# Kernel tuning notes

Hardware: AMD Instinct MI355X
Metric: run time of the kernel (lower is better)

## Reference

```python
import math
import jax
import jax.numpy as jnp
from jax import lax

D_MODEL = 1024
BATCH = 32
SEQ = 2048
DEPTH = 2
DEC_BATCH = 32
DEC_SEQ = 64
PAST_LEN = 4096

CHUNK = 64
N_A = DEPTH // 2
N_B = DEPTH - N_A
GROUP = 16
N_GROUPS = D_MODEL // GROUP
P_STATE = 64
HEAD_DIM = 64
V_DIM = 2 * HEAD_DIM
N_HEADS = D_MODEL // V_DIM
D_FF = ((8 * D_MODEL // 3 + 127) // 128) * 128
ROPE_THETA = 10000.0
Q_BLOCK = 128
ALPHA = (2 * DEPTH) ** 0.25
BETA = (8 * DEPTH) ** -0.25
LN_EPS = 1e-5
RMS_EPS = 1e-5


def layer_norm(x, g, b):
    xf = x.astype(jnp.float32)
    mu = jnp.mean(xf, axis=-1, keepdims=True)
    var = jnp.mean(jnp.square(xf - mu), axis=-1, keepdims=True)
    return ((xf - mu) * lax.rsqrt(var + LN_EPS) * g + b).astype(x.dtype)


def swiglu(x, w_in, w_out):
    a, gate = jnp.split(x @ w_in, 2, axis=-1)
    return (jax.nn.silu(a) * gate) @ w_out


def rope(x, pos):
    half = HEAD_DIM // 2
    inv = ROPE_THETA ** (-jnp.arange(half, dtype=jnp.float32) / half)
    ang = pos.astype(jnp.float32)[:, None] * inv[None, :]
    cos = jnp.cos(ang)[:, None, :]
    sin = jnp.sin(ang)[:, None, :]
    xf = x.astype(jnp.float32)
    x1, x2 = xf[..., :half], xf[..., half:]
    return jnp.concatenate([x1 * cos - x2 * sin, x1 * sin + x2 * cos], axis=-1).astype(x.dtype)


def s5_discretise(a_re, a_im, log_dt, b_re, b_im):
    f32 = jnp.float32
    lam_re = jnp.minimum(a_re.astype(f32), -1e-4)
    lam_im = a_im.astype(f32)
    dt = jnp.exp(log_dt.astype(f32))[:, None]
    mag = jnp.exp(lam_re * dt)
    lb_re = mag * jnp.cos(lam_im * dt)
    lb_im = mag * jnp.sin(lam_im * dt)
    den = lam_re * lam_re + lam_im * lam_im
    n_re = lb_re - 1.0
    c_re = (n_re * lam_re + lb_im * lam_im) / den
    c_im = (lb_im * lam_re - n_re * lam_im) / den
    b_re = b_re.astype(f32)
    b_im = b_im.astype(f32)
    bb_re = c_re[..., None] * b_re - c_im[..., None] * b_im
    bb_im = c_re[..., None] * b_im + c_im[..., None] * b_re
    return lb_re, lb_im, bb_re, bb_im


def complex_affine_combine(e1, e2):
    a1r, a1i, b1r, b1i = e1
    a2r, a2i, b2r, b2i = e2
    return (a2r * a1r - a2i * a1i,
            a2r * a1i + a2i * a1r,
            a2r * b1r - a2i * b1i + b2r,
            a2r * b1i + a2i * b1r + b2i)


def s5_mixer(x, h0_re, h0_im, a_re, a_im, log_dt, b_re, b_im, c_re, c_im, d_skip, w_glu):
    B, L, _ = x.shape
    f32 = jnp.float32
    lb_re, lb_im, bb_re, bb_im = s5_discretise(a_re, a_im, log_dt, b_re, b_im)
    c_re = c_re.astype(f32)
    c_im = c_im.astype(f32)
    blk = min(CHUNK, L)
    n_blk = L // blk
    u = x.astype(f32)
    u_blocks = u.reshape(B, n_blk, blk, N_GROUPS, GROUP).transpose(1, 0, 2, 3, 4)

    def block_step(carry, u_blk):
        h_re, h_im = carry
        bu_re = jnp.einsum('gpc,btgc->btgp', bb_re, u_blk)
        bu_im = jnp.einsum('gpc,btgc->btgp', bb_im, u_blk)
        bu_re = bu_re.at[:, 0].add(lb_re * h_re - lb_im * h_im)
        bu_im = bu_im.at[:, 0].add(lb_re * h_im + lb_im * h_re)
        a_r = jnp.broadcast_to(lb_re, bu_re.shape)
        a_i = jnp.broadcast_to(lb_im, bu_im.shape)
        _, _, hs_re, hs_im = lax.associative_scan(complex_affine_combine, (a_r, a_i, bu_re, bu_im), axis=1)
        y_blk = jnp.einsum('gcp,btgp->btgc', c_re, hs_re) - jnp.einsum('gcp,btgp->btgc', c_im, hs_im)
        return (hs_re[:, -1], hs_im[:, -1]), y_blk

    (h_re, h_im), y = lax.scan(block_step, (h0_re.astype(f32), h0_im.astype(f32)), u_blocks)
    y = y.transpose(1, 0, 2, 3, 4).reshape(B, L, D_MODEL) + d_skip.astype(f32) * u
    z = jax.nn.gelu(y).astype(x.dtype)
    out, gate = jnp.split(z @ w_glu, 2, axis=-1)
    return out * jax.nn.sigmoid(gate), h_re, h_im


def shared_kv(h, pos, w_kv):
    B, L, _ = h.shape
    k, v = jnp.split(h @ w_kv, 2, axis=-1)
    k = rope(k.reshape(B, L, 2 * N_HEADS, HEAD_DIM), pos).reshape(B, L, N_HEADS, 2, HEAD_DIM)
    return k, v.reshape(B, L, N_HEADS, V_DIM)


def diff_attend(q, q_pos, segments, lam):
    scale = HEAD_DIM ** -0.5
    scores = []
    for k, _, k_pos in segments:
        s = jnp.einsum('bqhmd,bkhmd->bhmqk', q, k).astype(jnp.float32) * scale
        visible = (k_pos[None, :] // CHUNK) <= (q_pos[:, None] // CHUNK)
        scores.append(jnp.where(visible, s, -1e30))
    p = jax.nn.softmax(jnp.concatenate(scores, axis=-1), axis=-1)
    p = p[:, :, 0] - lam * p[:, :, 1]
    out = 0.0
    start = 0
    for k, v, _ in segments:
        n = k.shape[1]
        out = out + jnp.einsum('bhqk,bkhe->bqhe', p[..., start:start + n].astype(v.dtype), v)
        start += n
    return out


def diff_attention(x, pos, k_sh, v_sh, k_past, v_past, pos_past, w_q, lam_vec, subln_g, w_o, layer_idx):
    B, L, _ = x.shape
    q = rope((x @ w_q).reshape(B, L, 2 * N_HEADS, HEAD_DIM), pos).reshape(B, L, N_HEADS, 2, HEAD_DIM)
    lam_init = 0.8 - 0.6 * math.exp(-0.3 * layer_idx)
    lv = lam_vec.astype(jnp.float32)
    lam = jnp.exp(jnp.sum(lv[0] * lv[1])) - jnp.exp(jnp.sum(lv[2] * lv[3])) + lam_init
    segments = [(k_sh, v_sh, pos)]
    if k_past is not None:
        segments = [(k_past, v_past, pos_past)] + segments
    if L <= Q_BLOCK:
        o = diff_attend(q, pos, segments, lam)
    else:
        n_qb = L // Q_BLOCK
        q_blocks = q.reshape(B, n_qb, Q_BLOCK, N_HEADS, 2, HEAD_DIM).transpose(1, 0, 2, 3, 4, 5)
        pos_blocks = pos.reshape(n_qb, Q_BLOCK)
        o = lax.map(lambda qp: diff_attend(qp[0], qp[1], segments, lam), (q_blocks, pos_blocks))
        o = o.transpose(1, 0, 2, 3, 4).reshape(B, L, N_HEADS, V_DIM)
    of = o.astype(jnp.float32)
    of = of * lax.rsqrt(jnp.mean(of * of, axis=-1, keepdims=True) + RMS_EPS) * subln_g * (1.0 - lam_init)
    return of.astype(x.dtype).reshape(B, L, D_MODEL) @ w_o


def run_trunk(x, pos, h0_re, h0_im, k_past, v_past, pos_past, w):
    new_re, new_im = [], []
    k_sh = v_sh = None
    for l in range(DEPTH):
        if l == N_A:
            k_sh, v_sh = shared_kv(x, pos, w['attn_w_kv'])
        g, b = w['ln_g'][l], w['ln_b'][l]
        x = layer_norm(ALPHA * x + 0.5 * swiglu(x, w['ffn_w_in'][l, 0], w['ffn_w_out'][l, 0]), g[0], b[0])
        if l < N_A:
            y, hr, hi = s5_mixer(x, h0_re[l], h0_im[l], w['ssm_a_re'][l], w['ssm_a_im'][l], w['ssm_log_dt'][l],
                                 w['ssm_b_re'][l], w['ssm_b_im'][l], w['ssm_c_re'][l], w['ssm_c_im'][l],
                                 w['ssm_d'][l], w['ssm_w_glu'][l])
            new_re.append(hr)
            new_im.append(hi)
        else:
            j = l - N_A
            y = diff_attention(x, pos, k_sh, v_sh, k_past, v_past, pos_past, w['attn_w_q'][j], w['attn_lam'][j],
                               w['attn_subln_g'][j], w['attn_w_o'][j], l)
        x = layer_norm(ALPHA * x + y, g[1], b[1])
        x = layer_norm(ALPHA * x + 0.5 * swiglu(x, w['ffn_w_in'][l, 1], w['ffn_w_out'][l, 1]), g[2], b[2])
    return x, jnp.stack(new_re), jnp.stack(new_im), k_sh, v_sh


def setup_inputs(seed: int = 0) -> dict:
    key = jax.random.key(seed)
    ks = jax.random.split(key, 24)
    f32 = jnp.float32

    def nrm(k, shape, s):
        return jax.random.normal(k, shape, f32) * s

    D = D_MODEL
    x_prompt = nrm(ks[0], (BATCH, SEQ, D), 1.0)
    x_sample = nrm(ks[1], (DEC_BATCH, DEC_SEQ, D), 1.0)
    cache_k = nrm(ks[2], (DEC_BATCH, PAST_LEN, N_HEADS, 2, HEAD_DIM), 1.0)
    cache_v = nrm(ks[3], (DEC_BATCH, PAST_LEN, N_HEADS, V_DIM), 1.0)
    state_ssm_re = nrm(ks[4], (N_A, DEC_BATCH, N_GROUPS, P_STATE), 0.1)
    state_ssm_im = nrm(ks[5], (N_A, DEC_BATCH, N_GROUPS, P_STATE), 0.1)
    ln_g = 1.0 + nrm(ks[6], (DEPTH, 3, D), 0.01)
    ln_b = nrm(ks[7], (DEPTH, 3, D), 0.01)
    ffn_w_in = nrm(ks[8], (DEPTH, 2, D, 2 * D_FF), D ** -0.5)
    ffn_w_out = nrm(ks[9], (DEPTH, 2, D_FF, D), (D_FF ** -0.5) * BETA)
    ssm_a_re = -0.5 + nrm(ks[10], (N_A, N_GROUPS, P_STATE), 0.01)
    ssm_a_im = math.pi * jnp.arange(P_STATE, dtype=f32) + nrm(ks[11], (N_A, N_GROUPS, P_STATE), 0.01)
    ssm_log_dt = jax.random.uniform(ks[12], (N_A, N_GROUPS), f32, math.log(1e-3), math.log(1e-1))
    ssm_b_re = nrm(ks[13], (N_A, N_GROUPS, P_STATE, GROUP), (2 * GROUP) ** -0.5)
    ssm_b_im = nrm(ks[14], (N_A, N_GROUPS, P_STATE, GROUP), (2 * GROUP) ** -0.5)
    ssm_c_re = nrm(ks[15], (N_A, N_GROUPS, GROUP, P_STATE), P_STATE ** -0.5)
    ssm_c_im = nrm(ks[16], (N_A, N_GROUPS, GROUP, P_STATE), P_STATE ** -0.5)
    ssm_d = nrm(ks[17], (N_A, D), 1.0)
    glu_scale = jnp.concatenate([jnp.full((D,), BETA, f32), jnp.ones((D,), f32)])
    ssm_w_glu = nrm(ks[18], (N_A, D, 2 * D), D ** -0.5) * glu_scale
    attn_w_q = nrm(ks[19], (N_B, D, D), D ** -0.5)
    kv_scale = jnp.concatenate([jnp.ones((D,), f32), jnp.full((D,), BETA, f32)])
    attn_w_kv = nrm(ks[20], (D, 2 * D), D ** -0.5) * kv_scale
    attn_lam = nrm(ks[21], (N_B, 4, HEAD_DIM), 0.1)
    attn_subln_g = 1.0 + nrm(ks[22], (N_B, V_DIM), 0.01)
    attn_w_o = nrm(ks[23], (N_B, D, D), (D ** -0.5) * BETA)
    return {'x_prompt': x_prompt, 'x_sample': x_sample, 'cache_k': cache_k, 'cache_v': cache_v,
            'state_ssm_re': state_ssm_re, 'state_ssm_im': state_ssm_im,
            'ln_g': ln_g, 'ln_b': ln_b, 'ffn_w_in': ffn_w_in, 'ffn_w_out': ffn_w_out,
            'ssm_a_re': ssm_a_re, 'ssm_a_im': ssm_a_im, 'ssm_log_dt': ssm_log_dt,
            'ssm_b_re': ssm_b_re, 'ssm_b_im': ssm_b_im, 'ssm_c_re': ssm_c_re, 'ssm_c_im': ssm_c_im,
            'ssm_d': ssm_d, 'ssm_w_glu': ssm_w_glu,
            'attn_w_q': attn_w_q, 'attn_w_kv': attn_w_kv, 'attn_lam': attn_lam,
            'attn_subln_g': attn_subln_g, 'attn_w_o': attn_w_o}


def reference(x_prompt, x_sample, cache_k, cache_v, state_ssm_re, state_ssm_im,
              ln_g, ln_b, ffn_w_in, ffn_w_out,
              ssm_a_re, ssm_a_im, ssm_log_dt, ssm_b_re, ssm_b_im, ssm_c_re, ssm_c_im, ssm_d, ssm_w_glu,
              attn_w_q, attn_w_kv, attn_lam, attn_subln_g, attn_w_o):
    w = {'ln_g': ln_g, 'ln_b': ln_b, 'ffn_w_in': ffn_w_in, 'ffn_w_out': ffn_w_out,
         'ssm_a_re': ssm_a_re, 'ssm_a_im': ssm_a_im, 'ssm_log_dt': ssm_log_dt,
         'ssm_b_re': ssm_b_re, 'ssm_b_im': ssm_b_im, 'ssm_c_re': ssm_c_re, 'ssm_c_im': ssm_c_im,
         'ssm_d': ssm_d, 'ssm_w_glu': ssm_w_glu,
         'attn_w_q': attn_w_q, 'attn_w_kv': attn_w_kv, 'attn_lam': attn_lam,
         'attn_subln_g': attn_subln_g, 'attn_w_o': attn_w_o}
    b_p, l_p, _ = x_prompt.shape
    pos_p = jnp.arange(l_p, dtype=jnp.int32)
# ... rest of the reference not shown
```

## Files before the change

kernel.hip:

```cpp
#include <hip/hip_runtime.h>
#include <hip/hip_bf16.h>
#include <cstdio>
#include <cstdint>
#include <cmath>
#ifndef MK_ONE_LAUNCH
#define MK_ONE_LAUNCH 1
#endif
namespace pg8 {
#define PG8_LAS __attribute__((address_space(3)))
typedef unsigned short bf16_t;
typedef short bf16x8 __attribute__((ext_vector_type(8)));
typedef float f32x4 __attribute__((ext_vector_type(4)));
typedef unsigned u32x4 __attribute__((ext_vector_type(4)));
constexpr int BM = 256, BK = 64, HALF = 128, HTB = HALF * BK * 2  , STAGE_BYTES = 8 * HTB, NXCD = 8, WGM = 8;

__host__ __device__ __forceinline__ int lds_byte(int r, int c) { const int st = (r >> 4) * 2 + (c >> 5), rr = r & 15, cc = c & 31, ob = rr * 64 + cc * 2; return st * 1024 + (ob ^ (((ob >> 9) & 1) << 5)); }
__host__ __device__ __forceinline__ void stage_rc(int b, int& R, int& C) { const int st = b / 1024, sb = b % 1024, swz = sb ^ (((sb >> 9) & 1) << 5); R = (st >> 1) * 16 + swz / 64; C = (st & 1) * 32 + (swz % 64) / 2; }
__host__ __device__ __forceinline__ int perm32(int rho) { const int n = rho >> 4, i = rho & 15; return 8 * (i >> 2) + 4 * n + (i & 3); }

struct Unit { int pm, pn; };
struct Gemm { const bf16_t* A; const bf16_t* Bt; int M, N, K; };

struct StaticOrder {
    int nM, nN, nwg, G, c;
// ... 314 lines not shown
  kf[0]=*(const __attribute__((address_space(3))) bf16x8*)(kp);      kf[1]=*(const __attribute__((address_space(3))) bf16x8*)(kp+512);
  kf[2]=*(const __attribute__((address_space(3))) bf16x8*)(kp+2048); kf[3]=*(const __attribute__((address_space(3))) bf16x8*)(kp+2560);
  kf[4]=*(const __attribute__((address_space(3))) bf16x8*)(kp+4096); kf[5]=*(const __attribute__((address_space(3))) bf16x8*)(kp+4608);
  kf[6]=*(const __attribute__((address_space(3))) bf16x8*)(kp+6144); kf[7]=*(const __attribute__((address_space(3))) bf16x8*)(kp+6656);
}
__device__ __forceinline__ void kload2(bf16x8*kf,lds_cptr kp,int j){ kf[2*j]=*(const __attribute__((address_space(3))) bf16x8*)(kp+j*2048); kf[2*j+1]=*(const __attribute__((address_space(3))) bf16x8*)(kp+j*2048+512); }
__device__ __forceinline__ s16x4 vtr(lds_cptr p){ return __builtin_bit_cast(s16x4,__builtin_amdgcn_ds_read_tr16_b64_v4i16((__attribute__((address_space(3))) v4i16_t*)p)); }
__device__ __forceinline__ float rowmax(const f32x16&p0,const f32x16&p1){
  float a=max3f(p0[0],p0[1],p1[0]),b=max3f(p0[2],p0[3],p1[1]);a=max3f(a,p1[2],p1[3]);
  #pragma unroll
  for(int r=4;r<16;r+=4){a=max3f(a,p0[r],p0[r+1]);b=max3f(b,p0[r+2],p0[r+3]);a=max3f(a,p1[r],p1[r+1]);b=max3f(b,p1[r+2],p1[r+3]);}
  const float m=max2f(a,b);
  auto rr=__builtin_amdgcn_permlane32_swap(__float_as_uint(m),__float_as_uint(m),false,false);
  return max2f(__uint_as_float(rr[0]),__uint_as_float(rr[1]));
}
__device__ __forceinline__ void pv(f32x16*o,int vb,bf16x8 pa0,bf16x8 pa1,bf16x8 pa2,bf16x8 pa3){
  #pragma unroll
  for(int d0=0;d0<2;++d0){s16x4 lo[4],hi[4];
    #pragma unroll
    for(int ks=0;ks<4;++ks){
      asm volatile("ds_read_b64_tr_b16 %0,%1 offset:%c2":"=&v"(lo[ks]):"v"(vb),"i"(d0*4096+ks*1024):"memory");
      asm volatile("ds_read_b64_tr_b16 %0,%1 offset:%c2":"=&v"(hi[ks]):"v"(vb),"i"(d0*4096+ks*1024+512):"memory");}
    asm volatile("s_waitcnt lgkmcnt(0)":::"memory");SBAR();
    #define PK(k) (bf16x8){lo[k][0],lo[k][1],lo[k][2],lo[k][3],hi[k][0],hi[k][1],hi[k][2],hi[k][3]}
    o[d0]=__builtin_amdgcn_mfma_f32_32x32x16_bf16(pa0,PK(0),o[d0],0,0,0);
    o[d0]=__builtin_amdgcn_mfma_f32_32x32x16_bf16(pa1,PK(1),o[d0],0,0,0);
    o[d0]=__builtin_amdgcn_mfma_f32_32x32x16_bf16(pa2,PK(2),o[d0],0,0,0);
    o[d0]=__builtin_amdgcn_mfma_f32_32x32x16_bf16(pa3,PK(3),o[d0],0,0,0);
    #undef PK
  }
}

#ifndef ATTN_STORE16
#define ATTN_STORE16(p,v) (*(u32x4*)(p)=(v))
#endif
template<int THRL> __device__ __forceinline__ void attn_unit(const bf16*Qw,const bf16*__restrict__ Kh,const bf16*__restrict__ Vh,bf16*Ow,int NTr,char*shm){
  const int tid=threadIdx.x,lane=tid&63,r32=lane&31,hi=lane>>5; const int wid=__builtin_amdgcn_readfirstlane(tid>>6);
  const int wm=wid>>2, wv=(wid>>1)&1;
  const unsigned lds0=(unsigned)(uintptr_t)shm;
  float*wsf=(float*)(shm+LDS_WS)+wid*64;
  const char*Kb=uni64(Kh); const char*Vb=uni64(Vh);
  const unsigned kvoff=(unsigned)((lane*DM+wid*8)*2);
  const unsigned vvoff=(unsigned)(((16*(wid&3)+(lane>>2))*DM+(wid>>2)*32+(lane&3)*8)*2);
  const unsigned kdst=lds0+LDS_K+wid*1024, vdst=lds0+LDS_V+wid*1024;
  const int NT=(NTr<=4)?4:((NTr+1)&~1); const int tmax=NTr-1;
  #define TCL(t) (((t)<tmax)?(t):tmax)
  #define DMA_K(t,slot) do{ const char*b_=Kb+(long)TCL(t)*(KVBLK*DM*2); glds16s(b_,kvoff,(unsigned)__builtin_amdgcn_readfirstlane(kdst+(slot))); glds16s(b_+128,kvoff,(unsigned)__builtin_amdgcn_readfirstlane(kdst+SLOTB+(slot))); }while(0)
  #define DMA_V(t,slot) do{ const char*b_=Vb+(long)TCL(t)*(KVBLK*DM*2); glds16s(b_,vvoff,(unsigned)__builtin_amdgcn_readfirstlane(vdst+(slot))); glds16s(b_+128,vvoff,(unsigned)__builtin_amdgcn_readfirstlane(vdst+SLOTB+(slot))); }while(0)
  const int vb0=(int)(lds0+LDS_V)+wv*SLOTB+((lane>>4)&1)*32+(lane&3)*8+(4*hi+((lane&15)>>2))*64;
  const char*Kbase=shm+LDS_K+wm*SLOTB; bf16x8 kf[8];
  const lds_cptr shm3=(lds_cptr)shm; const lds_cptr kp0=shm3+LDS_K+wm*SLOTB+hi*1024+r32*16; const lds_cptr vp0=shm3+LDS_V+wv*SLOTB+((lane>>4)&1)*32+(lane&3)*8+(4*hi+((lane&15)>>2))*64;
  DMA_K(0,0);DMA_V(0,0);DMA_K(1,RSLOT);
  bf16x8 qr[4];
  #pragma unroll
  for(int d0=0;d0<4;++d0)qr[d0]=*reinterpret_cast<const bf16x8*>(&Qw[(long)r32*DM+d0*16+hi*8]);
  float mhat=0.f,l_reg=0.f;f32x16 o[2];o[0]=f32x16{};o[1]=f32x16{};f32x16 negm; _Pragma("unroll") for(int r_=0;r_<16;++r_){ float z_; asm volatile("v_mov_b32 %0, 0":"=v"(z_)); negm[r_]=z_; }
  #define CMASK(P0,P1,t) do{ if((t)>=NTr){ _Pragma("unroll") for(int r_=0;r_<16;++r_){P0[r_]=-INFINITY;P1[r_]=-INFINITY;} } }while(0)
  bool resc=false;
  #define START(P0,P1) do{ const float rm=rowmax(P0,P1); resc=false; \
    { const float dl=rm; mhat=fadd_s(mhat,dl); \
      _Pragma("unroll") for(int r=0;r<16;++r){P0[r]=fsub_s(P0[r],dl);P1[r]=fsub_s(P1[r],dl);} \
      _Pragma("unroll") for(int r=0;r<16;++r)negm[r]=-mhat; asm volatile("":"+v"(negm)); } \
    _Pragma("unroll") for(int r=0;r<16;++r)P0[r]=__builtin_amdgcn_exp2f(P0[r]); }while(0)
  #define RESC() do{ if(resc){ asm volatile("s_waitcnt lgkmcnt(0)":::"memory"); \
      _Pragma("unroll") for(int d_=0;d_<2;++d_) _Pragma("unroll") for(int r=0;r<16;++r)o[d_][r]*=wsf[crow(r,hi)]; } }while(0)
  f32x16 pA0,pA1,pB0,pB1;
  int sl_prev=0,sl_cur=0,sl_next=RSLOT;
  #define ROT() do{sl_prev=sl_cur;sl_cur=sl_next;sl_next=(sl_next==(NSLOT-1)*RSLOT)?0:sl_next+RSLOT;}while(0)
  DMA_K(2,2*RSLOT);
  WAIT_BAR(6);
  qkt(pA0,pA1,Kbase,qr,negm,r32,hi);asm volatile("s_nop 15\n\ts_nop 7":"+v"(pA0),"+v"(pA1));
  START(pA0,pA1);
  _Pragma("unroll") for(int r=0;r<16;++r)pA1[r]=__builtin_amdgcn_exp2f(pA1[r]);
  WAIT_BAR(0);
  DMA_K(3,0);DMA_V(1,RSLOT);
  ROT();
  kload8(kf,kp0+sl_cur);
  WAIT_BAR(4);
  s16x4 vlo[8],vhi[8]; u32x4 pw0,pw1,pw2,pw3;
  #define PKW(P,B) cvtpk_s(P[B],P[B+1])
  #define PAF(k) __builtin_bit_cast(bf16x8,pw##k)
  #define VFR(i) (bf16x8){vlo[i][0],vlo[i][1],vlo[i][2],vlo[i][3],vhi[i][0],vhi[i][1],vhi[i][2],vhi[i][3]}
  #define PIN(x) asm volatile("":"+v"(x))
  #define MX3(a,b,c) __builtin_fmaxf(__builtin_fmaxf((a),(b)),(c))
  #define GAPA(MF,A0,A1,A2,A3,W0,W1,PW) do{ MF; sacc+=A0; sacc+=A1; sacc+=A2; sacc+=A3; PIN(sacc); W0; W1; PIN(PW); SBAR(); }while(0)
  #define EX(v) __builtin_amdgcn_exp2f(v)
  #define GAPB(MF,X,B) do{ MF; X[B]=EX(X[B]); X[B+1]=EX(X[B+1]); X[B+2]=EX(X[B+2]); X[B+3]=EX(X[B+3]); PIN(X); SBAR(); }while(0)
  #define VRD(i) do{ vlo[i]=vtr(vp_+(((i)>>2)*4096+((i)&3)*1024)); vhi[i]=vtr(vp_+(((i)>>2)*4096+((i)&3)*1024+512)); }while(0)
  #define KRD(G,j) do{ if(G){ kload2(kf,kp0+sl_next,j); SBAR(); } }while(0)
  #define STEP(C0,C1,P0,P1,t,GK,GV,GL) do{ SBAR(); \
    const lds_cptr vp_=vp0+sl_prev; \
    VRD(0); SBAR(); float sacc=(P0[0]+P0[1]); \
    GAPA(C0=__builtin_amdgcn_mfma_f32_32x32x16_bf16(kf[0],qr[0],negm,0,0,0), P0[2],P0[3],P0[4],P0[5],     pw0[0]=PKW(P0,0), pw0[1]=PKW(P0,2), pw0); \
    VRD(4); SBAR(); GAPA(C1=__builtin_amdgcn_mfma_f32_32x32x16_bf16(kf[1],qr[0],negm,0,0,0), P0[6],P0[7],P0[8],P0[9],     pw0[2]=PKW(P0,4), pw0[3]=PKW(P0,6), pw0); \
    VRD(1); SBAR(); GAPA(C0=__builtin_amdgcn_mfma_f32_32x32x16_bf16(kf[2],qr[1],C0,0,0,0),   P0[10],P0[11],P0[12],P0[13], pw1[0]=PKW(P0,8), pw1[1]=PKW(P0,10), pw1); \
    VRD(5); SBAR(); GAPA(C1=__builtin_amdgcn_mfma_f32_32x32x16_bf16(kf[3],qr[1],C1,0,0,0),   P0[14],P0[15],P1[0],P1[1],   pw1[2]=PKW(P0,12),pw1[3]=PKW(P0,14), pw1); \
    VRD(2); SBAR(); GAPA(C0=__builtin_amdgcn_mfma_f32_32x32x16_bf16(kf[4],qr[2],C0,0,0,0),   P1[2],P1[3],P1[4],P1[5],     pw2[0]=PKW(P1,0), pw2[1]=PKW(P1,2), pw2); \
    VRD(6); SBAR(); GAPA(C1=__builtin_amdgcn_mfma_f32_32x32x16_bf16(kf[5],qr[2],C1,0,0,0),   P1[6],P1[7],P1[8],P1[9],     pw2[2]=PKW(P1,4), pw2[3]=PKW(P1,6), pw2); \
    VRD(3); SBAR(); GAPA(C0=__builtin_amdgcn_mfma_f32_32x32x16_bf16(kf[6],qr[3],C0,0,0,0),   P1[10],P1[11],P1[12],P1[13], pw3[0]=PKW(P1,8), pw3[1]=PKW(P1,10), pw3); \
    VRD(7); SBAR(); GAPA(C1=__builtin_amdgcn_mfma_f32_32x32x16_bf16(kf[7],qr[3],C1,0,0,0),   P1[14],P1[15],0.f,0.f,       pw3[2]=PKW(P1,12),pw3[3]=PKW(P1,14), pw3); \
    l_reg+=sacc; \
    if(GK){DMA_K((t)+3,sl_cur);} if(GV){DMA_V((t)+1,sl_next);} \
    CMASK(C0,C1,t); \
    { float a=MX3(C0[0],C0[1],C1[0]),b=MX3(C0[2],C0[3],C1[1]); a=MX3(a,C1[2],C1[3]); \
      _Pragma("unroll") for(int r=4;r<16;r+=4){a=MX3(a,C0[r],C0[r+1]);b=MX3(b,C0[r+2],C0[r+3]);a=MX3(a,C1[r],C1[r+1]);b=MX3(b,C1[r+2],C1[r+3]);} \
      float rm=__builtin_fmaxf(a,b); { auto rr=__builtin_amdgcn_permlane32_swap(__float_as_uint(rm),__float_as_uint(rm),false,false); rm=__builtin_fmaxf(__uint_as_float(rr[0]),__uint_as_float(rr[1])); } \
      resc=false; \
      if(__builtin_expect(__any(rm>(float)THRL),0)){ const float dl=__builtin_fmaxf(rm,0.f); mhat+=dl; \
// ... 2 lines not shown
        const float f=__builtin_amdgcn_exp2f(-dl); l_reg*=f; if(hi==0)wsf[r32]=f; resc=true; } } \
    SBAR(); \
    GAPB(o[0]=__builtin_amdgcn_mfma_f32_32x32x16_bf16(PAF(0),VFR(0),o[0],0,0,0), C0,0); \
    GAPB(o[1]=__builtin_amdgcn_mfma_f32_32x32x16_bf16(PAF(0),VFR(4),o[1],0,0,0), C0,4); \
    KRD(GL,0); GAPB(o[0]=__builtin_amdgcn_mfma_f32_32x32x16_bf16(PAF(1),VFR(1),o[0],0,0,0), C0,8); \
    KRD(GL,1); GAPB(o[1]=__builtin_amdgcn_mfma_f32_32x32x16_bf16(PAF(1),VFR(5),o[1],0,0,0), C0,12); \
    KRD(GL,2); GAPB(o[0]=__builtin_amdgcn_mfma_f32_32x32x16_bf16(PAF(2),VFR(2),o[0],0,0,0), C1,0); \
    KRD(GL,3); GAPB(o[1]=__builtin_amdgcn_mfma_f32_32x32x16_bf16(PAF(2),VFR(6),o[1],0,0,0), C1,4); \
    GAPB(o[0]=__builtin_amdgcn_mfma_f32_32x32x16_bf16(PAF(3),VFR(3),o[0],0,0,0), C1,8); \
    GAPB(o[1]=__builtin_amdgcn_mfma_f32_32x32x16_bf16(PAF(3),VFR(7),o[1],0,0,0), C1,12); \
    }while(0)
  int t=1;
  #undef CMASK
  #define CMASK(P0,P1,t) do{}while(0)
  for(;t+5<NT;t+=2){
    STEP(pB0,pB1,pA0,pA1,t,true,true,true);     WAIT_BAR(4); RESC(); ROT();
    STEP(pA0,pA1,pB0,pB1,t+1,true,true,true);   WAIT_BAR(4); RESC(); ROT();
  }
  #undef CMASK
  #define CMASK(P0,P1,t) do{ if((t)>=NTr){ _Pragma("unroll") for(int r_=0;r_<16;++r_){P0[r_]=-INFINITY;P1[r_]=-INFINITY;} } }while(0)
  #define ENDW(tt) do{ if((tt)+3<NT){WAIT_BAR(4);} else if((tt)+2<NT){WAIT_BAR(2);} else {WAIT_BAR(0);} }while(0)
  for(;t+1<NT;t+=2){
    STEP(pB0,pB1,pA0,pA1,t,(t+3<NT),(t+1<NT),(t+1<NT));       ENDW(t);   RESC(); ROT();
    STEP(pA0,pA1,pB0,pB1,t+1,(t+4<NT),(t+2<NT),(t+2<NT));     ENDW(t+1); RESC(); ROT();
  }
  STEP(pB0,pB1,pA0,pA1,NT-1,false,false,false); RESC();
  { float sacc=pB0[0]+pB0[1]; _Pragma("unroll") for(int r=2;r<16;++r)sacc+=pB0[r]; _Pragma("unroll") for(int r=0;r<16;++r)sacc+=pB1[r]; l_reg+=sacc;
    pw0=(u32x4){PKW(pB0,0),PKW(pB0,2),PKW(pB0,4),PKW(pB0,6)};pw1=(u32x4){PKW(pB0,8),PKW(pB0,10),PKW(pB0,12),PKW(pB0,14)};pw2=(u32x4){PKW(pB1,0),PKW(pB1,2),PKW(pB1,4),PKW(pB1,6)};pw3=(u32x4){PKW(pB1,8),PKW(pB1,10),PKW(pB1,12),PKW(pB1,14)};
    SBAR(); pv(o,vb0+sl_cur,PAF(0),PAF(1),PAF(2),PAF(3)); }
  #undef PKW
  #undef PAF
  #undef VFR
  #undef PIN
  #undef MX3
  #undef GAPA
  #undef GAPB
  #undef EX
  #undef VRD
  #undef KRD
  #undef STEP
  #undef ENDW
  {auto rr=__builtin_amdgcn_permlane32_swap(__float_as_uint(l_reg),__float_as_uint(l_reg),false,false);l_reg=__uint_as_float(rr[0])+__uint_as_float(rr[1]);}
  if(hi==0)wsf[32+r32]=l_reg;asm volatile("s_waitcnt lgkmcnt(0)":::"memory");
  float rli[16];
  #pragma unroll
  for(int r=0;r<16;++r)rli[r]=__builtin_amdgcn_rcpf(wsf[32+crow(r,hi)]);
  { bf16*stg=(bf16*)(shm+LDS_OST)+wid*2048;
    #pragma unroll
    for(int r=0;r<16;++r){const int orow=crow(r,hi);
      #pragma unroll
      for(int d0=0;d0<2;++d0)stg[orow*64+d0*32+r32]=__float2bfloat16(o[d0][r]*rli[r]);}
    asm volatile("s_waitcnt lgkmcnt(0)":::"memory");
    #pragma unroll
    for(int i=0;i<4;++i){const int row=i*8+(lane>>3),ch=lane&7; const u32x4 v=*(const u32x4*)(stg+row*64+ch*8); ATTN_STORE16(Ow+(long)row*DM+ch*8,v);} }
  asm volatile("s_waitcnt lgkmcnt(0)\n\ts_barrier":::"memory");
  #undef DMA_K
  #undef DMA_V
  #undef TCL
  #undef CMASK
  #undef START
  #undef RESC
  #undef ROT
}
constexpr int ATTN_LDS_BYTES=LDS_BYTES;
#undef SBAR
#undef WAIT_BAR
}
constexpr int NWAVES = 8;
#ifndef MK_ONE_LAUNCH
#define MK_ONE_LAUNCH 1
#endif
constexpr int DMODEL = 1024, DFF = 2816, MP = 65536, MS = 2048, MT = MP + MS;
constexpr int NSTREAM_P = 32, SEQ_P = 2048, NSTREAM_S = 32, SEQ_S = 64, PAST = 4096, KCL = PAST + SEQ_S;
constexpr int NPHASE = 22;
constexpr float LN_EPSF = 1e-5f, RMS_EPSF = 1e-5f;
constexpr float LAM_INIT = 0.35550906759096924f;
constexpr size_t O_Y = 0, O_PSR = (size_t)MT * 1024, O_PSI = O_PSR + 131072, O_PK = O_PSI + 131072, O_PV = O_PK + (size_t)MP * 1024,
                 O_SSR = O_PV + (size_t)MP * 1024, O_SSI = O_SSR + 131072, O_SK = O_SSI + 131072, O_SV = O_SK + (size_t)MS * 1024, O_END = O_SV + (size_t)MS * 1024;
static_assert(O_END == 208142336ull, "output size");
constexpr size_t MiB = 1u << 20;
constexpr size_t WS_CTL = 0, CTL_ZERO_BYTES = 1 * MiB;
constexpr size_t WS_RC = 1 * MiB, WS_RS = 2 * MiB;
constexpr size_t WS_S5 = 3 * MiB;
constexpr size_t WS_WIN = 4 * MiB, WIN_BYTES = 11 * MiB;
constexpr size_t WS_WOUT = 48 * MiB, WOUT_BYTES = 5767168;
constexpr size_t WS_WGLU = 72 * MiB, WS_WQ = 76 * MiB, WS_WKV = 78 * MiB, WS_WO = 82 * MiB;
constexpr size_t WS_XB = 84 * MiB;
constexpr size_t WS_TB = WS_XB + 132 * MiB;
constexpr size_t WS_HB = WS_TB + 132 * MiB;
constexpr size_t WS_ZB = WS_HB, WS_QB = WS_HB, WS_O2 = WS_HB + 132 * MiB;
constexpr size_t WS_KB = WS_HB + 363 * MiB, WS_VB = WS_KB + 128 * MiB;
constexpr size_t WS_KC = WS_VB + 128 * MiB, WS_VC = WS_KC + 260 * MiB;
constexpr size_t WS_END = WS_VC + 260 * MiB;
static_assert(WS_WOUT + 4 * WOUT_BYTES <= WS_WGLU && WS_WIN + 4 * WIN_BYTES <= WS_WOUT, "weight map");
constexpr int CW_TMO = 0, CW_BAR = 4096;
constexpr int RING_BYTES = 133120;
constexpr int LDSCTL_OFF = 135168, MISC_OFF = LDSCTL_OFF + 320, LDS_BYTES = 147456;
static_assert(attn_body::ATTN_LDS_BYTES <= RING_BYTES && pg8::STAGE_BYTES <= RING_BYTES && MISC_OFF + 128 <= LDS_BYTES, "LDS map");

#define GAS __attribute__((address_space(1)))
#define LAS __attribute__((address_space(3)))
typedef unsigned short bf16;
typedef unsigned v4u __attribute__((ext_vector_type(4)));
typedef unsigned v2u __attribute__((ext_vector_type(2)));
typedef float f32x4 __attribute__((ext_vector_type(4)));
typedef GAS unsigned gu32;
#define RLX_AGENT __ATOMIC_RELAXED, __HIP_MEMORY_SCOPE_AGENT
// ... 348 lines not shown
            s5_f32x16 xr[2], xi[2];
            const s5_f32x16 z16 = {};
#pragma unroll
            for (int pb = 0; pb < 2; ++pb) { xr[pb] = __builtin_amdgcn_mfma_f32_32x32x16_bf16(ua, bre[pb], z16, 0, 0, 0); xi[pb] = __builtin_amdgcn_mfma_f32_32x32x16_bf16(ua, bim[pb], z16, 0, 0, 0); }
#pragma unroll
            for (int pb = 0; pb < 2; ++pb) {
                const float l1r = L[pb][0][0], l1i = L[pb][0][1], l4r = L[pb][3][0], l4i = L[pb][3][1];
#pragma unroll
                for (int q = 0; q < 4; ++q)
#pragma unroll
                    for (int i = 1; i < 4; ++i) { const float pr = xr[pb][4 * q + i - 1], pi = xi[pb][4 * q + i - 1];
                        xr[pb][4 * q + i] += l1r * pr - l1i * pi; xi[pb][4 * q + i] += l1r * pi + l1i * pr; }
                float cr[9], ci[9]; cr[0] = h[pb][0]; ci[0] = h[pb][1];
#pragma unroll
                for (int q = 0; q < 4; ++q) {
                    const float er = xr[pb][4 * q + 3], ei = xi[pb][4 * q + 3];
                    const auto sr = __builtin_amdgcn_permlane32_swap(__float_as_uint(er), __float_as_uint(er), false, false);
                    const auto si = __builtin_amdgcn_permlane32_swap(__float_as_uint(ei), __float_as_uint(ei), false, false);
                    const float e0r = __uint_as_float(sr[0]), e1r = __uint_as_float(sr[1]), e0i = __uint_as_float(si[0]), e1i = __uint_as_float(si[1]);
                    cr[2 * q + 1] = l4r * cr[2 * q] - l4i * ci[2 * q] + e0r; ci[2 * q + 1] = l4r * ci[2 * q] + l4i * cr[2 * q] + e0i;
                    cr[2 * q + 2] = l4r * cr[2 * q + 1] - l4i * ci[2 * q + 1] + e1r; ci[2 * q + 2] = l4r * ci[2 * q + 1] + l4i * cr[2 * q + 1] + e1i;
                }
                h[pb][0] = cr[8]; h[pb][1] = ci[8];
#pragma unroll
                for (int q = 0; q < 4; ++q) { const float mr = hi ? cr[2 * q + 1] : cr[2 * q], mi = hi ? ci[2 * q + 1] : ci[2 * q];
#pragma unroll
                    for (int i = 0; i < 4; ++i) { xr[pb][4 * q + i] += L[pb][i][0] * mr - L[pb][i][1] * mi; xi[pb][4 * q + i] += L[pb][i][0] * mi + L[pb][i][1] * mr; } }
#pragma unroll
                for (int r = 0; r < 16; ++r) hw[((r & 3) + 8 * (r >> 2)) * (S5_RS / 4) + 32 * pb] = pk2(xr[pb][r], xi[pb][r]);
            }
            s5_f32x16 yt = {};
#pragma unroll
            for (int kb = 0; kb < 8; ++kb) { const s5_bf16x8 hf = *(const LAS s5_bf16x8*)(hr + 32 * kb); yt = __builtin_amdgcn_mfma_f32_32x32x16_bf16(cm[kb], hf, yt, 0, 0, 0); }
            {
                float z[8];
                z[0] = gelu_tanh(yt[0] + dk[0] * bflo(u0.x)); z[1] = gelu_tanh(yt[1] + dk[1] * bfhi(u0.x)); z[2] = gelu_tanh(yt[2] + dk[2] * bflo(u0.y)); z[3] = gelu_tanh(yt[3] + dk[3] * bfhi(u0.y));
                z[4] = gelu_tanh(yt[4] + dk[4] * bflo(u1.x)); z[5] = gelu_tanh(yt[5] + dk[5] * bfhi(u1.x)); z[6] = gelu_tanh(yt[6] + dk[6] * bflo(u1.y)); z[7] = gelu_tanh(yt[7] + dk[7] * bfhi(u1.y));
                bf16* zp = A.ZB + (row0 + (size_t)sc * 32 + p32) * 1024 + g * 16 + 4 * hi;
                v2u o; o.x = pk2(z[0], z[1]); o.y = pk2(z[2], z[3]); *(GAS v2u*)zp = o;
                o.x = pk2(z[4], z[5]); o.y = pk2(z[6], z[7]); *(GAS v2u*)(zp + 8) = o;
            }
            u0 = n0; u1 = n1;
        }
        if (hi == 0) {
            float* ore = A.out + (pass == 0 ? O_PSR : O_SSR) + (size_t)(stream * 64 + g) * 64 + p32;
            ore[0] = h[0][0]; ore[32] = h[1][0]; ore[131072] = h[0][1]; ore[131072 + 32] = h[1][1];
        }
    }
}
__device__ __forceinline__ void attention_phase(char* lds, const bf16* QB, const bf16* KB, const bf16* VB, const bf16* KC, const bf16* VC, bf16* O1, bf16* O2, int vcu, int G) {
    typedef attn_body::bf16 abf;
    const int wid = __builtin_amdgcn_readfirstlane((int)(threadIdx.x >> 6)), wm = wid >> 2, wv = (wid >> 1) & 1, qh = wid & 1;
    const int ngrp = G / 32;
    for (int grp = vcu / 32; grp < 8; grp += ngrp) {
        const int c = vcu % 32;
        for (int s = 0; s < 33; ++s) {
            const bool smp = (s == c); const int i = s - (s > c ? 1 : 0);
            const int bh = grp * 32 + (smp ? c : i), b = bh >> 3, h = bh & 7, j = (i & 1) ? 31 - c : c;
            const size_t qrow = smp ? (size_t)MP + (size_t)b * SEQ_S + 32 * qh : (size_t)b * SEQ_P + 64 * j + 32 * qh;
            const size_t krow = smp ? (size_t)b * KCL : (size_t)b * SEQ_P;
            const bf16* Kh = (smp ? KC : KB) + krow * 1024 + h * 128; const bf16* Vh = (smp ? VC : VB) + krow * 1024 + h * 128;
            attn_body::attn_unit<8>((const abf*)(QB + qrow * 1024 + h * 128 + wm * 64), (const abf*)Kh, (const abf*)Vh, (abf*)((wm ? O2 : O1) + qrow * 1024 + h * 128 + wv * 64), smp ? KCL / 64 : j + 1, lds);
        }
    }
}

struct Args { const float* in[24]; float* out; unsigned char* ws; int ph_lo, ph_hi, li, pad; };
__global__ void __launch_bounds__(NWAVES * 64, 2) yoco_fwd(Args args) {
    extern __shared__ __attribute__((aligned(16))) unsigned char lds[];
    LAS unsigned char* const L = (LAS unsigned char*)lds;
    volatile LAS unsigned* MISC = (volatile LAS unsigned*)(L + MISC_OFF);
    const int tid = threadIdx.x, lane = tid & 63, wave = __builtin_amdgcn_readfirstlane(tid >> 6);
    const int G = gridDim.x; const int bx = blockIdx.x; const int vcu = (G % 8 == 0) ? (bx % 8) * (G / 8) + bx / 8 : bx;
    const int gw = vcu * NWAVES + wave, NGW = G * NWAVES;
    unsigned char* ws = args.ws;
    gu32* ctl = (gu32*)(ws + WS_CTL);
    for (int u = tid; u < (LDS_BYTES - LDSCTL_OFF) / 4; u += NWAVES * 64) ((LAS unsigned*)(L + LDSCTL_OFF))[u] = 0u;
    __syncthreads();
    XcdBarrier bar; bar.bar = (unsigned*)(ctl + CW_BAR); bar.x = 0; bar.st = nullptr;
#if MK_ONE_LAUNCH
    bar = xcd_barrier_post((unsigned*)(ctl + CW_BAR), MISC + 8);
#endif
    const int lo = args.ph_lo, hi = args.ph_hi;
#ifndef PHMASK
#define PHMASK 0xffffffffu
#endif
#define IN(k) (((PHMASK >> (k)) & 1u) && lo <= (k) && (k) < hi)
#define SEAM(k) do { if (IN(k) && IN((k) + 1)) xcd_barrier(bar); } while (0)
    const float *x_prompt = args.in[0], *x_sample = args.in[1], *cache_k = args.in[2], *cache_v = args.in[3], *st_re = args.in[4], *st_im = args.in[5], *ln_g = args.in[6], *ln_b = args.in[7],
                *ffn_w_in = args.in[8], *ffn_w_out = args.in[9], *a_re = args.in[10], *a_im = args.in[11], *log_dt = args.in[12], *b_re = args.in[13], *b_im = args.in[14], *c_re = args.in[15],
                *c_im = args.in[16], *ssm_d = args.in[17], *w_glu = args.in[18], *w_q = args.in[19], *w_kv = args.in[20], *attn_lam = args.in[21], *subln_g = args.in[22], *w_o = args.in[23];
    float* out = args.out;
    bf16* XB = (bf16*)(ws + WS_XB); bf16* TB = (bf16*)(ws + WS_TB); bf16* HB = (bf16*)(ws + WS_HB); bf16* ZB = (bf16*)(ws + WS_ZB); bf16* QB = (bf16*)(ws + WS_QB); bf16* O2 = (bf16*)(ws + WS_O2);
    bf16* KB = (bf16*)(ws + WS_KB); bf16* VB = (bf16*)(ws + WS_VB); bf16* KC = (bf16*)(ws + WS_KC); bf16* VC = (bf16*)(ws + WS_VC);
    const float* RC = (const float*)(ws + WS_RC); const float* RS = (const float*)(ws + WS_RS);
#define WIN(i) ((const bf16*)(ws + WS_WIN + (size_t)(i) * WIN_BYTES))
#define WOUT(i) ((const bf16*)(ws + WS_WOUT + (size_t)(i) * WOUT_BYTES))
#define FFN_UP(i) do { pg8::Gemm g{XB, WIN(i), MT, 2 * DFF, DMODEL}; pg8::StaticOrder S; S.init(MT, 2 * DFF, G, bx); pg8::EpiSwiglu E{HB, DFF}; \
        pg8::gemm_phase<pg8::EpiSwiglu, pg8::StaticOrder, true, true>(L, g, S, E); } while (0)
#define FFN_DOWN(i) do { pg8::Gemm g{HB, WOUT(i), MT, DMODEL, DFF}; pg8::StaticOrder S; S.init(MT, DMODEL, G, bx); pg8::EpiResid E{XB, TB, 0.5f}; \
        pg8::gemm_phase<pg8::EpiResid, pg8::StaticOrder, true, true>(L, g, S, E); } while (0)
    constexpr size_t CC_N = 2 * (size_t)NSTREAM_S * PAST * 1024 / 8;
#define CACHE_PART(f0, f1) CACHE_PART_N(1056, f0, f1)
#define CACHE_PART_N(nwg, f0, f1) do { const int ntail = (nwg) % G; if (bx >= ntail && G > ntail) cache_cvt_part(cache_k, cache_v, ws, (size_t)(CC_N * (f0)), (size_t)(CC_N * (f1)), (size_t)(bx - ntail) * 512 + tid, (size_t)(G - ntail) * 512); } while (0)
#define LNORM(i, Yo) ln_phase(TB, ln_g + (i) * 1024, ln_b + (i) * 1024, XB, (Yo), gw, NGW, lane)

    if (IN(0)) { P0Args A{x_prompt, x_sample, cache_k, cache_v, ffn_w_in, ffn_w_out, w_glu, w_q, w_kv, w_o, a_re, a_im, log_dt, b_re, b_im, ws}; p0_prologue(A, L, vcu, G, wave, lane);
#if defined(PROBE_PRO2)
        __syncthreads(); p0_prologue(A, L, vcu, G, wave, lane);
#endif
    } SEAM(0);
    if (IN(1)) { FFN_UP(0);
#if defined(PROBE_UP2)
        FFN_UP(0);
#endif
// ... 75 lines not shown
```

Baseline: 7.221 ms.

## Add 128-row prompt attention unit computing full V width per wave

Adds attn_unit2, in which each wave covers all 128 value columns, with Q staged in LDS and four output accumulators. The prompt work is regrouped into 128-query-row tiles, with four waves each taking 32 rows and sharing every K/V tile streamed through LDS. The schedule loop drops from 33 to 17 units per CU. The aim is to halve the K/V tile loads and loop overhead per query row, at the cost of more registers and a per-wave causal limit (NTw) on masking. Q and output addressing also switch to uniform-base-plus-offset form.

```diff
diff --git a/kernel.hip b/kernel.hip
--- a/kernel.hip
+++ b/kernel.hip
@@ -390,8 +390,8 @@
   const lds_cptr shm3=(lds_cptr)shm; const lds_cptr kp0=shm3+LDS_K+wm*SLOTB+hi*1024+r32*16; const lds_cptr vp0=shm3+LDS_V+wv*SLOTB+((lane>>4)&1)*32+(lane&3)*8+(4*hi+((lane&15)>>2))*64;
   DMA_K(0,0);DMA_V(0,0);DMA_K(1,RSLOT);
   bf16x8 qr[4];
-  #pragma unroll
-  for(int d0=0;d0<4;++d0)qr[d0]=*reinterpret_cast<const bf16x8*>(&Qw[(long)r32*DM+d0*16+hi*8]);
+  { const char*Qb=uni64(Qw); const unsigned qoff=(unsigned)((r32*DM+hi*8)*2);
+    _Pragma("unroll") for(int d0=0;d0<4;++d0)qr[d0]=*reinterpret_cast<const bf16x8*>(Qb+qoff+d0*32); }
   float mhat=0.f,l_reg=0.f;f32x16 o[2];o[0]=f32x16{};o[1]=f32x16{};f32x16 negm; _Pragma("unroll") for(int r_=0;r_<16;++r_){ float z_; asm volatile("v_mov_b32 %0, 0":"=v"(z_)); negm[r_]=z_; }
   #define CMASK(P0,P1,t) do{ if((t)>=NTr){ _Pragma("unroll") for(int r_=0;r_<16;++r_){P0[r_]=-INFINITY;P1[r_]=-INFINITY;} } }while(0)
   bool resc=false;
@@ -500,7 +500,159 @@
       for(int d0=0;d0<2;++d0)stg[orow*64+d0*32+r32]=__float2bfloat16(o[d0][r]*rli[r]);}
     asm volatile("s_waitcnt lgkmcnt(0)":::"memory");
     #pragma unroll
-    for(int i=0;i<4;++i){const int row=i*8+(lane>>3),ch=lane&7; const u32x4 v=*(const u32x4*)(stg+row*64+ch*8); ATTN_STORE16(Ow+(long)row*DM+ch*8,v);} }
+    for(int i=0;i<4;++i){const int row=i*8+(lane>>3),ch=lane&7; const u32x4 v=*(const u32x4*)(stg+row*64+ch*8); ATTN_STORE16(const_cast<char*>(uni64(Ow))+(unsigned)(((i*8+(lane>>3))*DM+ch*8)*2),v);} }
+  asm volatile("s_waitcnt lgkmcnt(0)\n\ts_barrier":::"memory");
+  #undef DMA_K
+  #undef DMA_V
+  #undef TCL
+  #undef CMASK
+  #undef START
+  #undef RESC
+  #undef ROT
+}
+template<int THRL> __device__ __forceinline__ void attn_unit2(const bf16*Qw,const bf16*__restrict__ Kh,const bf16*__restrict__ Vh,bf16*Ow,int NTr,int NTw,char*shm){
+  const int tid=threadIdx.x,lane=tid&63,r32=lane&31,hi=lane>>5; const int wid=__builtin_amdgcn_readfirstlane(tid>>6);
+  const int wm=wid>>2;
+  const unsigned lds0=(unsigned)(uintptr_t)shm;
+  float*wsf=(float*)(shm+LDS_WS)+wid*64;
+  const char*Kb=uni64(Kh); const char*Vb=uni64(Vh);
+  const unsigned kvoff=(unsigned)((lane*DM+wid*8)*2);
+  const unsigned vvoff=(unsigned)(((16*(wid&3)+(lane>>2))*DM+(wid>>2)*32+(lane&3)*8)*2);
+  const unsigned kdst=lds0+LDS_K+wid*1024, vdst=lds0+LDS_V+wid*1024;
+  const int NT=(NTr<=4)?4:((NTr+1)&~1); const int tmax=NTr-1;
+  #define TCL(t) (((t)<tmax)?(t):tmax)
+  #define DMA_K(t,slot) do{ const char*b_=Kb+(long)TCL(t)*(KVBLK*DM*2); glds16s(b_,kvoff,(unsigned)__builtin_amdgcn_readfirstlane(kdst+(slot))); glds16s(b_+128,kvoff,(unsigned)__builtin_amdgcn_readfirstlane(kdst+SLOTB+(slot))); }while(0)
+  #define DMA_V(t,slot) do{ const char*b_=Vb+(long)TCL(t)*(KVBLK*DM*2); glds16s(b_,vvoff,(unsigned)__builtin_amdgcn_readfirstlane(vdst+(slot))); glds16s(b_+128,vvoff,(unsigned)__builtin_amdgcn_readfirstlane(vdst+SLOTB+(slot))); }while(0)
+  const int vb0=(int)(lds0+LDS_V)+((lane>>4)&1)*32+(lane&3)*8+(4*hi+((lane&15)>>2))*64;
+  const char*Kbase=shm+LDS_K+wm*SLOTB; bf16x8 kf[8];
+  const lds_cptr shm3=(lds_cptr)shm; const lds_cptr kp0=shm3+LDS_K+wm*SLOTB+hi*1024+r32*16; const lds_cptr vp0=shm3+LDS_V+((lane>>4)&1)*32+(lane&3)*8+(4*hi+((lane&15)>>2))*64;
+  DMA_K(0,0);DMA_V(0,0);DMA_K(1,RSLOT);
+  bf16x8 qr[4];
+  { const char*Qb=uni64(Qw); const unsigned qoff=(unsigned)((r32*DM+hi*8)*2);
+    _Pragma("unroll") for(int d0=0;d0<4;++d0)qr[d0]=*reinterpret_cast<const bf16x8*>(Qb+qoff+d0*32); }
+  const lds_cptr qp0=shm3+LDS_OST+wid*4096+lane*16;
+  #pragma unroll
+  for(int d0=0;d0<4;++d0)*(__attribute__((address_space(3))) bf16x8*)(shm3+LDS_OST+wid*4096+lane*16+d0*1024)=qr[d0];
+  float mhat=0.f,l_reg=0.f;f32x16 o[4];o[0]=f32x16{};o[1]=f32x16{};o[2]=f32x16{};o[3]=f32x16{};const f32x16 negm=f32x16{};
+  #define CMASK(P0,P1,t) do{ if((t)>=NTw){ _Pragma("unroll") for(int r_=0;r_<16;++r_){P0[r_]=-INFINITY;P1[r_]=-INFINITY;} } }while(0)
+  bool resc=false;
+  #define START(P0,P1) do{ const float rm=rowmax(P0,P1); resc=false; mhat=rm; \
+    _Pragma("unroll") for(int r=0;r<16;++r)P0[r]=__builtin_amdgcn_exp2f(P0[r]-mhat); }while(0)
+  #define RESC() do{ if(resc){ asm volatile("s_waitcnt lgkmcnt(0)":::"memory"); \
+      _Pragma("unroll") for(int d_=0;d_<4;++d_) _Pragma("unroll") for(int r=0;r<16;++r)o[d_][r]*=wsf[crow(r,hi)]; } }while(0)
+  f32x16 pA0,pA1,pB0,pB1;
+  int sl_prev=0,sl_cur=0,sl_next=RSLOT;
+  #define ROT() do{sl_prev=sl_cur;sl_cur=sl_next;sl_next=(sl_next==(NSLOT-1)*RSLOT)?0:sl_next+RSLOT;}while(0)
+  DMA_K(2,2*RSLOT);
+  WAIT_BAR(6);
+  qkt(pA0,pA1,Kbase,qr,negm,r32,hi);asm volatile("s_nop 15\n\ts_nop 7":"+v"(pA0),"+v"(pA1));
+  START(pA0,pA1);
+  _Pragma("unroll") for(int r=0;r<16;++r)pA1[r]=__builtin_amdgcn_exp2f(pA1[r]-mhat);
+  WAIT_BAR(0);
+  DMA_K(3,0);DMA_V(1,RSLOT);
+  ROT();
+  kload8(kf,kp0+sl_cur);
+  WAIT_BAR(4);
+  s16x4 vlo[8],vhi[8]; u32x4 pw0,pw1,pw2,pw3;
+  #define PKW(P,B) cvtpk_s(P[B],P[B+1])
+  #define PAF(k) __builtin_bit_cast(bf16x8,pw##k)
+  #define VFR(i) (bf16x8){vlo[i][0],vlo[i][1],vlo[i][2],vlo[i][3],vhi[i][0],vhi[i][1],vhi[i][2],vhi[i][3]}
+  #define PIN(x) asm volatile("":"+v"(x))
+  #define MX3(a,b,c) __builtin_fmaxf(__builtin_fmaxf((a),(b)),(c))
+  #define GAPA(MF,A0,A1,A2,A3,W0,W1,PW) do{ MF; sacc+=A0; sacc+=A1; sacc+=A2; sacc+=A3; PIN(sacc); W0; W1; PIN(PW); SBAR(); }while(0)
+  #define EX(v) __builtin_amdgcn_exp2f((v)-mhat)
+  #define GAPB(MF,X,B) do{ MF; X[B]=EX(X[B]); X[B+1]=EX(X[B+1]); X[B+2]=EX(X[B+2]); X[B+3]=EX(X[B+3]); PIN(X); SBAR(); }while(0)
+  #define VRD(i) do{ vlo[i]=vtr(vp_+(((i)>>2)*4096+((i)&3)*1024)); vhi[i]=vtr(vp_+(((i)>>2)*4096+((i)&3)*1024+512)); }while(0)
+  #define KRD(G,j) do{ if(G){ kload2(kf,kp0+sl_next,j); SBAR(); } }while(0)
+  #define VRD2(i) do{ vlo[i]=vtr(vp_+(SLOTB+((i)>>2)*4096+((i)&3)*1024)); vhi[i]=vtr(vp_+(SLOTB+((i)>>2)*4096+((i)&3)*1024+512)); SBAR(); }while(0)
+  #define GAPC(MF) do{ MF; SBAR(); }while(0)
+  #define STEP(C0,C1,P0,P1,t,GK,GV,GL) do{ SBAR(); \
+    const lds_cptr vp_=vp0+sl_prev; \
+    bf16x8 q0_,q1_,q2_,q3_; \
+    VRD(0); q0_=*(const __attribute__((address_space(3))) bf16x8*)(qp0); SBAR(); float sacc=(P0[0]+P0[1]); \
+    GAPA(C0=__builtin_amdgcn_mfma_f32_32x32x16_bf16(kf[0],q0_,negm,0,0,0), P0[2],P0[3],P0[4],P0[5],     pw0[0]=PKW(P0,0), pw0[1]=PKW(P0,2), pw0); \
+    VRD(4); q1_=*(const __attribute__((address_space(3))) bf16x8*)(qp0+1024); SBAR(); GAPA(C1=__builtin_amdgcn_mfma_f32_32x32x16_bf16(kf[1],q0_,negm,0,0,0), P0[6],P0[7],P0[8],P0[9],     pw0[2]=PKW(P0,4), pw0[3]=PKW(P0,6), pw0); \
+    VRD(1); SBAR(); GAPA(C0=__builtin_amdgcn_mfma_f32_32x32x16_bf16(kf[2],q1_,C0,0,0,0),   P0[10],P0[11],P0[12],P0[13], pw1[0]=PKW(P0,8), pw1[1]=PKW(P0,10), pw1); \
+    VRD(5); q2_=*(const __attribute__((address_space(3))) bf16x8*)(qp0+2048); SBAR(); GAPA(C1=__builtin_amdgcn_mfma_f32_32x32x16_bf16(kf[3],q1_,C1,0,0,0),   P0[14],P0[15],P1[0],P1[1],   pw1[2]=PKW(P0,12),pw1[3]=PKW(P0,14), pw1); \
+    VRD(2); SBAR(); GAPA(C0=__builtin_amdgcn_mfma_f32_32x32x16_bf16(kf[4],q2_,C0,0,0,0),   P1[2],P1[3],P1[4],P1[5],     pw2[0]=PKW(P1,0), pw2[1]=PKW(P1,2), pw2); \
+    VRD(6); q3_=*(const __attribute__((address_space(3))) bf16x8*)(qp0+3072); SBAR(); GAPA(C1=__builtin_amdgcn_mfma_f32_32x32x16_bf16(kf[5],q2_,C1,0,0,0),   P1[6],P1[7],P1[8],P1[9],     pw2[2]=PKW(P1,4), pw2[3]=PKW(P1,6), pw2); \
+    VRD(3); SBAR(); GAPA(C0=__builtin_amdgcn_mfma_f32_32x32x16_bf16(kf[6],q3_,C0,0,0,0),   P1[10],P1[11],P1[12],P1[13], pw3[0]=PKW(P1,8), pw3[1]=PKW(P1,10), pw3); \
+    VRD(7); SBAR(); GAPA(C1=__builtin_amdgcn_mfma_f32_32x32x16_bf16(kf[7],q3_,C1,0,0,0),   P1[14],P1[15],0.f,0.f,       pw3[2]=PKW(P1,12),pw3[3]=PKW(P1,14), pw3); \
+    l_reg+=sacc; \
+    if(GK){DMA_K((t)+3,sl_cur);} if(GV){DMA_V((t)+1,sl_next);} \
+    CMASK(C0,C1,t); \
+    { float a=MX3(C0[0],C0[1],C1[0]),b=MX3(C0[2],C0[3],C1[1]); a=MX3(a,C1[2],C1[3]); \
+      _Pragma("unroll") for(int r=4;r<16;r+=4){a=MX3(a,C0[r],C0[r+1]);b=MX3(b,C0[r+2],C0[r+3]);a=MX3(a,C1[r],C1[r+1]);b=MX3(b,C1[r+2],C1[r+3]);} \
+      float rm=__builtin_fmaxf(a,b); { auto rr=__builtin_amdgcn_permlane32_swap(__float_as_uint(rm),__float_as_uint(rm),false,false); rm=__builtin_fmaxf(__uint_as_float(rr[0]),__uint_as_float(rr[1])); } \
+      rm-=mhat; resc=false; \
+      if(__builtin_expect(__any(rm>(float)THRL),0)){ const float dl=__builtin_fmaxf(rm,0.f); mhat+=dl; \
+        const float f=__builtin_amdgcn_exp2f(-dl); l_reg*=f; if(hi==0)wsf[r32]=f; resc=true; } } \
+    SBAR(); \
+    GAPB(o[0]=__builtin_amdgcn_mfma_f32_32x32x16_bf16(PAF(0),VFR(0),o[0],0,0,0), C0,0);  VRD2(0); \
+    GAPB(o[1]=__builtin_amdgcn_mfma_f32_32x32x16_bf16(PAF(0),VFR(4),o[1],0,0,0), C0,4);  VRD2(4); \
+    GAPB(o[0]=__builtin_amdgcn_mfma_f32_32x32x16_bf16(PAF(1),VFR(1),o[0],0,0,0), C0,8);  VRD2(1); \
+    GAPB(o[1]=__builtin_amdgcn_mfma_f32_32x32x16_bf16(PAF(1),VFR(5),o[1],0,0,0), C0,12); VRD2(5); \
+    GAPB(o[0]=__builtin_amdgcn_mfma_f32_32x32x16_bf16(PAF(2),VFR(2),o[0],0,0,0), C1,0);  VRD2(2); \
+    GAPB(o[1]=__builtin_amdgcn_mfma_f32_32x32x16_bf16(PAF(2),VFR(6),o[1],0,0,0), C1,4);  VRD2(6); \
+    GAPB(o[0]=__builtin_amdgcn_mfma_f32_32x32x16_bf16(PAF(3),VFR(3),o[0],0,0,0), C1,8);  VRD2(3); \
+    GAPB(o[1]=__builtin_amdgcn_mfma_f32_32x32x16_bf16(PAF(3),VFR(7),o[1],0,0,0), C1,12); VRD2(7); \
+    GAPC(o[2]=__builtin_amdgcn_mfma_f32_32x32x16_bf16(PAF(0),VFR(0),o[2],0,0,0)); \
+    GAPC(o[3]=__builtin_amdgcn_mfma_f32_32x32x16_bf16(PAF(0),VFR(4),o[3],0,0,0)); \
+    KRD(GL,0); GAPC(o[2]=__builtin_amdgcn_mfma_f32_32x32x16_bf16(PAF(1),VFR(1),o[2],0,0,0)); \
+    KRD(GL,1); GAPC(o[3]=__builtin_amdgcn_mfma_f32_32x32x16_bf16(PAF(1),VFR(5),o[3],0,0,0)); \
+    KRD(GL,2); GAPC(o[2]=__builtin_amdgcn_mfma_f32_32x32x16_bf16(PAF(2),VFR(2),o[2],0,0,0)); \
+    KRD(GL,3); GAPC(o[3]=__builtin_amdgcn_mfma_f32_32x32x16_bf16(PAF(2),VFR(6),o[3],0,0,0)); \
+    GAPC(o[2]=__builtin_amdgcn_mfma_f32_32x32x16_bf16(PAF(3),VFR(3),o[2],0,0,0)); \
+    GAPC(o[3]=__builtin_amdgcn_mfma_f32_32x32x16_bf16(PAF(3),VFR(7),o[3],0,0,0)); \
+    }while(0)
+  int t=1;
+  #undef CMASK
+  #define CMASK(P0,P1,t) do{}while(0)
+  for(;t+5<NT;t+=2){
+    STEP(pB0,pB1,pA0,pA1,t,true,true,true);     WAIT_BAR(4); RESC(); ROT();
+    STEP(pA0,pA1,pB0,pB1,t+1,true,true,true);   WAIT_BAR(4); RESC(); ROT();
+  }
+  #undef CMASK
+  #define CMASK(P0,P1,t) do{ if((t)>=NTw){ _Pragma("unroll") for(int r_=0;r_<16;++r_){P0[r_]=-INFINITY;P1[r_]=-INFINITY;} } }while(0)
+  #define ENDW(tt) do{ if((tt)+3<NT){WAIT_BAR(4);} else if((tt)+2<NT){WAIT_BAR(2);} else {WAIT_BAR(0);} }while(0)
+  for(;t+1<NT;t+=2){
+    STEP(pB0,pB1,pA0,pA1,t,(t+3<NT),(t+1<NT),(t+1<NT));       ENDW(t);   RESC(); ROT();
+    STEP(pA0,pA1,pB0,pB1,t+1,(t+4<NT),(t+2<NT),(t+2<NT));     ENDW(t+1); RESC(); ROT();
+  }
+  STEP(pB0,pB1,pA0,pA1,NT-1,false,false,false); RESC();
+  { float sacc=pB0[0]+pB0[1]; _Pragma("unroll") for(int r=2;r<16;++r)sacc+=pB0[r]; _Pragma("unroll") for(int r=0;r<16;++r)sacc+=pB1[r]; l_reg+=sacc;
+    pw0=(u32x4){PKW(pB0,0),PKW(pB0,2),PKW(pB0,4),PKW(pB0,6)};pw1=(u32x4){PKW(pB0,8),PKW(pB0,10),PKW(pB0,12),PKW(pB0,14)};pw2=(u32x4){PKW(pB1,0),PKW(pB1,2),PKW(pB1,4),PKW(pB1,6)};pw3=(u32x4){PKW(pB1,8),PKW(pB1,10),PKW(pB1,12),PKW(pB1,14)};
+    SBAR(); pv(o,vb0+sl_cur,PAF(0),PAF(1),PAF(2),PAF(3)); pv(o+2,vb0+SLOTB+sl_cur,PAF(0),PAF(1),PAF(2),PAF(3)); }
+  #undef PKW
+  #undef PAF
+  #undef VFR
+  #undef PIN
+  #undef MX3
+  #undef GAPA
+  #undef GAPB
+  #undef EX
+  #undef VRD
+  #undef KRD
+  #undef VRD2
+  #undef GAPC
+  #undef STEP
+  #undef ENDW
+  {auto rr=__builtin_amdgcn_permlane32_swap(__float_as_uint(l_reg),__float_as_uint(l_reg),false,false);l_reg=__uint_as_float(rr[0])+__uint_as_float(rr[1]);}
+  if(hi==0)wsf[32+r32]=l_reg;asm volatile("s_waitcnt lgkmcnt(0)":::"memory");
+  float rli[16];
+  #pragma unroll
+  for(int r=0;r<16;++r)rli[r]=__builtin_amdgcn_rcpf(wsf[32+crow(r,hi)]);
+  { bf16*stg=(bf16*)(shm+LDS_OST)+wid*2048;
+    #pragma unroll
+    for(int hf=0;hf<2;++hf){
+      #pragma unroll
+      for(int r=0;r<16;++r){const int orow=crow(r,hi);
+        #pragma unroll
+        for(int d0=0;d0<2;++d0)stg[orow*64+d0*32+r32]=__float2bfloat16(o[2*hf+d0][r]*rli[r]);}
+      asm volatile("s_waitcnt lgkmcnt(0)":::"memory");
+      #pragma unroll
+      for(int i=0;i<4;++i){const int row=i*8+(lane>>3),ch=lane&7; const u32x4 v=*(const u32x4*)(stg+row*64+ch*8); ATTN_STORE16(const_cast<char*>(uni64(Ow))+(unsigned)(((i*8+(lane>>3))*DM+hf*64+ch*8)*2),v);}
+      asm volatile("s_waitcnt lgkmcnt(0)":::"memory"); } }
   asm volatile("s_waitcnt lgkmcnt(0)\n\ts_barrier":::"memory");
   #undef DMA_K
   #undef DMA_V
@@ -955,15 +1107,22 @@
     typedef attn_body::bf16 abf;
     const int wid = __builtin_amdgcn_readfirstlane((int)(threadIdx.x >> 6)), wm = wid >> 2, wv = (wid >> 1) & 1, qh = wid & 1;
     const int ngrp = G / 32;
+    const int qb = wid & 3;
     for (int grp = vcu / 32; grp < 8; grp += ngrp) {
-        const int c = vcu % 32;
-        for (int s = 0; s < 33; ++s) {
-            const bool smp = (s == c); const int i = s - (s > c ? 1 : 0);
-            const int bh = grp * 32 + (smp ? c : i), b = bh >> 3, h = bh & 7, j = (i & 1) ? 31 - c : c;
-            const size_t qrow = smp ? (size_t)MP + (size_t)b * SEQ_S + 32 * qh : (size_t)b * SEQ_P + 64 * j + 32 * qh;
-            const size_t krow = smp ? (size_t)b * KCL : (size_t)b * SEQ_P;
-            const bf16* Kh = (smp ? KC : KB) + krow * 1024 + h * 128; const bf16* Vh = (smp ? VC : VB) + krow * 1024 + h * 128;
-            attn_body::attn_unit<8>((const abf*)(QB + qrow * 1024 + h * 128 + wm * 64), (const abf*)Kh, (const abf*)Vh, (abf*)((wm ? O2 : O1) + qrow * 1024 + h * 128 + wv * 64), smp ? KCL / 64 : j + 1, lds);
+        const int c = vcu % 32, ch = c >> 1;
+        for (int s = 0; s < 17; ++s) {
+            const bool smp = (s == ch);
+            if (smp) {
+                const int bh = grp * 32 + c, b = bh >> 3, h = bh & 7;
+                const size_t qrow = (size_t)MP + (size_t)b * SEQ_S + 32 * qh;
+                attn_body::attn_unit<8>((const abf*)(QB + qrow * 1024 + h * 128 + wm * 64), (const abf*)(KC + (size_t)b * KCL * 1024 + h * 128), (const abf*)(VC + (size_t)b * KCL * 1024 + h * 128),
+                                        (abf*)((wm ? O2 : O1) + qrow * 1024 + h * 128 + wv * 64), KCL / 64, lds);
+            } else {
+                const int k = s - (s > ch ? 1 : 0), bh = grp * 32 + 2 * k + (c & 1), b = bh >> 3, h = bh & 7, jj = (k & 1) ? 15 - ch : ch;
+                const size_t qrow = (size_t)b * SEQ_P + 128 * jj + 32 * qb;
+                attn_body::attn_unit2<8>((const abf*)(QB + qrow * 1024 + h * 128 + wm * 64), (const abf*)(KB + (size_t)b * SEQ_P * 1024 + h * 128), (const abf*)(VB + (size_t)b * SEQ_P * 1024 + h * 128),
+                                         (abf*)((wm ? O2 : O1) + qrow * 1024 + h * 128), 2 * jj + 2, 2 * jj + 1 + (qb >> 1), lds);
+            }
         }
     }
 }
```

Result: faster. 6.952 ms (-3.7%).
